# Optimization experiments

Measured on AMD Instinct MI355X. Metric: run time of the kernel, lower is better.

The kernel has to match this reference:

```python
import math
import jax
import jax.numpy as jnp
from jax import lax

D_MODEL = 1024
BATCH = 1
SEQ = 16384
DEPTH = 2

N_EVEN = (DEPTH + 1) // 2
N_ODD = DEPTH // 2
D_FF = 2816
NORM_EPS = 1e-6
MIX_W = D_MODEL // 2

RET_HEADS = 4
RET_DK = MIX_W // RET_HEADS
RET_CHUNK = 128
ROPE_BASE = 10000.0
HEAD_NORM_EPS = 1e-6

SSM_HEAD_DIM = 64
SSM_HEADS = MIX_W // SSM_HEAD_DIM
SSM_GROUPS = 2
SSM_STATE = 64
SSM_CONV = 4
SSM_CHUNK = 128
SSM_XBC = MIX_W + 2 * SSM_GROUPS * SSM_STATE
SSM_NORM_EPS = 1e-5
DT_MIN = 1e-3
DT_MAX = 1e-1

LRU_BLOCKS = 4
LRU_BLOCK = MIX_W // LRU_BLOCKS
LRU_CONV = 4
LRU_C = 8.0

RWKV_HEAD_DIM = 64
RWKV_HEADS = MIX_W // RWKV_HEAD_DIM
DECAY_LORA = 64
ICL_LORA = 64
GATE_LORA = 160
RWKV_COLS = 3 * MIX_W + DECAY_LORA + ICL_LORA + GATE_LORA
RWKV_LN_EPS = 64e-5

AB_IN = 4 * MIX_W + MIX_W + SSM_XBC + SSM_HEADS
AB_SPLITS = (MIX_W, 2 * MIX_W, 3 * MIX_W, 4 * MIX_W, 5 * MIX_W, 5 * MIX_W + SSM_XBC)
CD_IN = 2 * MIX_W + RWKV_COLS
CD_SPLITS = (MIX_W, 2 * MIX_W)
RWKV_SPLITS = (MIX_W, 2 * MIX_W, 3 * MIX_W, 3 * MIX_W + DECAY_LORA, 3 * MIX_W + DECAY_LORA + ICL_LORA)


F32 = jnp.float32


def rms_norm(x, g, eps=NORM_EPS):
    xf = x.astype(F32)
    y = xf * lax.rsqrt(jnp.mean(xf * xf, axis=-1, keepdims=True) + eps)
    return (y * g.astype(F32)).astype(x.dtype)


def swiglu_ffn(h, wg, wu, wd):
    return (jax.nn.silu(h @ wg) * (h @ wu)) @ wd


def causal_dwconv(x, w, b):
    k_width, ch = w.shape
    y = lax.conv_general_dilated(x, w[:, None, :].astype(x.dtype), window_strides=(1,),
                                 padding=[(k_width - 1, 0)],
                                 dimension_numbers=('NWC', 'WIO', 'NWC'),
                                 feature_group_count=ch)
    return y + b


def token_shift(p, mu):
    prev = jnp.pad(p, ((0, 0), (1, 0), (0, 0)))[:, :-1]
    return p + (prev - p) * mu


def rotary(x):
    t_len, d = x.shape[1], x.shape[-1]
    inv_freq = ROPE_BASE ** (-jnp.arange(0, d, 2, dtype=F32) / d)
    ang = jnp.arange(t_len, dtype=F32)[:, None] * inv_freq[None, :]
    cos = jnp.cos(ang)[None, :, None, :]
    sin = jnp.sin(ang)[None, :, None, :]
    x1, x2 = jnp.split(x.astype(F32), 2, axis=-1)
    return jnp.concatenate([x1 * cos - x2 * sin, x2 * cos + x1 * sin], axis=-1)


def retention_chunked(q, k, v):
    bsz, t_len, nh, dk = q.shape
    dv = v.shape[-1]
    c = RET_CHUNK
    nc = t_len // c
    log_g = jnp.log1p(-(2.0 ** (-5.0 - jnp.arange(nh, dtype=F32))))
    q = q.reshape(bsz, nc, c, nh, dk)
    k = k.reshape(bsz, nc, c, nh, dk)
    v = v.reshape(bsz, nc, c, nh, dv)
    pos = jnp.arange(c, dtype=F32)
    rel = pos[:, None] - pos[None, :]
    decay_in = jnp.where(rel >= 0, jnp.exp(jnp.maximum(rel, 0.0)[None] * log_g[:, None, None]), 0.0)
    scores = jnp.einsum('bnihd,bnjhd->bnhij', q, k) * decay_in
    o = jnp.einsum('bnhij,bnjhe->bnihe', scores, v)
    k_to_end = jnp.exp((c - 1 - pos)[:, None] * log_g[None, :])
    kv = jnp.einsum('bnjhd,jh,bnjhe->nbhde', k, k_to_end, v)
    chunk_decay = jnp.exp(c * log_g)[None, :, None, None]

    def step(s, kv_n):
        return s * chunk_decay + kv_n, s

    _, s_prev = lax.scan(step, jnp.zeros((bsz, nh, dk, dv), F32), kv)
    q_from_start = jnp.exp((pos + 1.0)[:, None] * log_g[None, :])
    o = o + jnp.einsum('bnihd,ih,nbhde->bnihe', q, q_from_start, s_prev)
    return o.reshape(bsz, t_len, nh, dv)


def ssd_chunked(xdt, a_dt, bm, cm):
    bsz, t_len, nh, hp = xdt.shape
    ng, ns = bm.shape[-2:]
    hg = nh // ng
    l = SSM_CHUNK
    nc = t_len // l
    x = xdt.reshape(bsz, nc, l, ng, hg, hp)
    bm = bm.reshape(bsz, nc, l, ng, ns)
    cm = cm.reshape(bsz, nc, l, ng, ns)
    a = a_dt.reshape(bsz, nc, l, ng, hg).transpose(0, 3, 4, 1, 2)
    a_cs = jnp.cumsum(a, axis=-1)
    causal = jnp.tril(jnp.ones((l, l), dtype=bool))
    seg = a_cs[..., :, None] - a_cs[..., None, :]
    decay_in = jnp.exp(jnp.where(causal, seg, -jnp.inf))
    cb = jnp.einsum('bclgn,bcsgn->bgcls', cm, bm)
    y_diag = jnp.einsum('bgcls,bghcls,bcsghp->bclghp', cb, decay_in, x)
    decay_to_end = jnp.exp(a_cs[..., -1:] - a_cs)
    chunk_states = jnp.einsum('bclgn,bghcl,bclghp->cbghpn', bm, decay_to_end, x)
    chunk_decay = jnp.exp(a_cs[..., -1]).transpose(3, 0, 1, 2)

    def step(s, inp):
        st, dec = inp
        return s * dec[..., None, None] + st, s

    s0 = jnp.zeros(chunk_states.shape[1:], F32)
    _, s_prev = lax.scan(step, s0, (chunk_states, chunk_decay))
    y_off = jnp.einsum('bclgn,cbghpn,bghcl->bclghp', cm, s_prev, jnp.exp(a_cs))
    return (y_diag + y_off).reshape(bsz, t_len, nh, hp)


def mamba2_mix(z, xbc, dt, conv_w, conv_b, dt_bias, a_log, d_skip, norm_g):
    bsz, t_len, _ = z.shape
    xbc = jax.nn.silu(causal_dwconv(xbc, conv_w, conv_b))
    xs, bm, cm = jnp.split(xbc, (MIX_W, MIX_W + SSM_GROUPS * SSM_STATE), axis=-1)
    dt = jax.nn.softplus(dt + dt_bias.astype(F32))
    a = -jnp.exp(a_log.astype(F32))
    xs = xs.reshape(bsz, t_len, SSM_HEADS, SSM_HEAD_DIM)
    y = ssd_chunked(xs * dt[..., None], dt * a,
                    bm.reshape(bsz, t_len, SSM_GROUPS, SSM_STATE),
                    cm.reshape(bsz, t_len, SSM_GROUPS, SSM_STATE))
    y = y + d_skip.astype(F32)[:, None] * xs
    y = (y.reshape(bsz, t_len, MIX_W) * jax.nn.silu(z)).reshape(bsz, t_len, SSM_GROUPS, MIX_W // SSM_GROUPS)
    y = y * lax.rsqrt(jnp.mean(y * y, axis=-1, keepdims=True) + SSM_NORM_EPS)
    return y.reshape(bsz, t_len, MIX_W) * norm_g.astype(F32)


def mix_ab(h, w_in, conv_w, conv_b, dt_bias, a_log, d_skip, norm_g, w_out):
    bsz, t_len, _ = h.shape
    p = (h @ w_in).astype(F32)
    q, k, v, g, z, xbc, dt = jnp.split(p, AB_SPLITS, axis=-1)
    q = rotary(q.reshape(bsz, t_len, RET_HEADS, RET_DK))
    k = rotary(k.reshape(bsz, t_len, RET_HEADS, RET_DK)) * (RET_DK ** -0.5)
    o = retention_chunked(q, k, v.reshape(bsz, t_len, RET_HEADS, RET_DK))
    o = o * lax.rsqrt(jnp.mean(o * o, axis=-1, keepdims=True) + HEAD_NORM_EPS)
    y_ret = jax.nn.silu(g) * o.reshape(bsz, t_len, MIX_W)
    y_ssm = mamba2_mix(z, xbc, dt, conv_w, conv_b, dt_bias, a_log, d_skip, norm_g)
    y = jnp.concatenate([y_ret, y_ssm], axis=-1).astype(h.dtype)
    return y @ w_out


def rglru_mix(xb, gb, conv_w, conv_b, wa, ba, wx, bx, lam):
    bsz, t_len, _ = xb.shape
    xb = causal_dwconv(xb, conv_w, conv_b)
    xh = xb.reshape(bsz, t_len, LRU_BLOCKS, LRU_BLOCK)
    r = jax.nn.sigmoid(jnp.einsum('btnd,nde->btne', xh, wa) + ba).reshape(bsz, t_len, MIX_W)
    i = jax.nn.sigmoid(jnp.einsum('btnd,nde->btne', xh, wx) + bx).reshape(bsz, t_len, MIX_W)
    log_a = -LRU_C * r * jax.nn.softplus(-lam.astype(F32))
    a = jnp.exp(log_a)
    u = jnp.sqrt(-jnp.expm1(2.0 * log_a)) * (i * xb)

    def combine(left, right):
        a_l, h_l = left
        a_r, h_r = right
        return a_l * a_r, a_r * h_l + h_r

    _, hs = lax.associative_scan(combine, (a, u), axis=1)
    return hs * jax.nn.gelu(gb)


def rwkv7_recurrence(r, w, k, v, kk, b):
    bsz, _, nh, nd = r.shape

    def step(s, inp):
        r_t, w_t, k_t, v_t, kk_t, b_t = inp
        s_kk = jnp.einsum('bhvk,bhk->bhv', s, kk_t)
        s = s * w_t[:, :, None, :] - s_kk[..., None] * b_t[:, :, None, :] + v_t[..., None] * k_t[:, :, None, :]
        return s, jnp.einsum('bhvk,bhk->bhv', s, r_t)

    seq = (r.transpose(1, 0, 2, 3), w.transpose(1, 0, 2, 3), k.transpose(1, 0, 2, 3),
           v.transpose(1, 0, 2, 3), kk.transpose(1, 0, 2, 3), b.transpose(1, 0, 2, 3))
    _, y = lax.scan(step, jnp.zeros((bsz, nh, nd, nd), F32), seq)
    return y.transpose(1, 0, 2, 3)


def rwkv7_mix(p, mu, w0, w2, a0, a2, g2, k_k, k_a, r_k, ln_g, ln_b):
    bsz, t_len, _ = p.shape
    p = token_shift(p, mu)
    r, k, v, wl, al, gl = jnp.split(p, RWKV_SPLITS, axis=-1)
    w = -jax.nn.softplus(-(w0 + jnp.tanh(wl) @ w2)) - 0.5
    decay = jnp.exp(-jnp.exp(w))
    a = jax.nn.sigmoid(a0 + al @ a2)
    g = jax.nn.sigmoid(gl) @ g2

    def heads(t):
        return t.reshape(bsz, t_len, RWKV_HEADS, RWKV_HEAD_DIM)

    kk = heads(k * k_k)
    kk = kk / jnp.maximum(jnp.sqrt(jnp.sum(kk * kk, axis=-1, keepdims=True)), 1e-12)
    k = k * (1.0 + (a - 1.0) * k_a)
    rh, kh, vh = heads(r), heads(k), heads(v)
    y = rwkv7_recurrence(rh, heads(decay), kh, vh, kk, kk * heads(a))
    mean = jnp.mean(y, axis=-1, keepdims=True)
    var = jnp.mean(jnp.square(y - mean), axis=-1, keepdims=True)
    y = ((y - mean) * lax.rsqrt(var + RWKV_LN_EPS)).reshape(bsz, t_len, MIX_W) * ln_g + ln_b
    bonus = jnp.sum(rh * kh * r_k, axis=-1, keepdims=True) * vh
    y = y + bonus.reshape(bsz, t_len, MIX_W)
    return y * g


def mix_cd(h, w_in, lru_conv_w, lru_conv_b, lru_wa, lru_ba, lru_wx, lru_bx, lru_lambda,
           mu, w0, w2, a0, a2, g2, k_k, k_a, r_k, ln_g, ln_b, w_out):
    p = (h @ w_in).astype(F32)
    xb, gb, pr = jnp.split(p, CD_SPLITS, axis=-1)
    y_lru = rglru_mix(xb, gb, lru_conv_w, lru_conv_b, lru_wa, lru_ba, lru_wx, lru_bx, lru_lambda)
    y_rwkv = rwkv7_mix(pr, mu, w0, w2, a0, a2, g2, k_k, k_a, r_k, ln_g, ln_b)
    y = jnp.concatenate([y_lru, y_rwkv], axis=-1).astype(h.dtype)
    return y @ w_out


def setup_inputs(seed: int = 0) -> dict:
    key = jax.random.key(seed)
    keys = iter(jax.random.split(key, 64))

    def normal(shape, scale):
# ... rest of the reference not shown
```

## Files before the change

kernel.hip:

```cpp
#include <hip/hip_runtime.h>
#include <hip/hip_cooperative_groups.h>
#include <cstdio>
#include <cstdint>
namespace cg = cooperative_groups;
namespace pg8 {
#define PG8_LAS __attribute__((address_space(3)))
typedef unsigned short bf16_t;
typedef short bf16x8 __attribute__((ext_vector_type(8)));
typedef float f32x4 __attribute__((ext_vector_type(4)));
typedef unsigned u32x4 __attribute__((ext_vector_type(4)));
constexpr int BM = 256, BK = 64, HALF = 128, HTB = HALF * BK * 2  , STAGE_BYTES = 8 * HTB, NXCD = 8, WGM = 8;

__host__ __device__ __forceinline__ int lds_byte(int r, int c) { const int st = (r >> 4) * 2 + (c >> 5), rr = r & 15, cc = c & 31, ob = rr * 64 + cc * 2; return st * 1024 + (ob ^ (((ob >> 9) & 1) << 5)); }
__host__ __device__ __forceinline__ void stage_rc(int b, int& R, int& C) { const int st = b / 1024, sb = b % 1024, swz = sb ^ (((sb >> 9) & 1) << 5); R = (st >> 1) * 16 + swz / 64; C = (st & 1) * 32 + (swz % 64) / 2; }
__host__ __device__ __forceinline__ int perm32(int rho) { const int n = rho >> 4, i = rho & 15; return 8 * (i >> 2) + 4 * n + (i & 3); }

struct Unit { int pm, pn; };
struct Gemm { const bf16_t* A; const bf16_t* Bt; int M, N, K; };

struct StaticOrder {
    int nM, nN, nwg, G, c;
    __host__ __device__ void init(int M, int N, int G_, int c_) { nM = M / BM; nN = N / BM; nwg = nM * nN; G = G_; c = c_; }
    __host__ __device__ bool next(int i, Unit& u) const {
        const long L = (long)i * G + c; if (L >= nwg) return false;
// ... 96 lines not shown
        }
        if constexpr (ALIGN_EPI) { if (wr == 0) PG8_BAR; }
        if constexpr (!Epi::AFTER_DRAIN) { E(acc, cur, wr, wc, fr, fq); S.done(cur); }
        if (!has_next) break;
#pragma unroll
        for (int a = 0; a < 2; ++a)
#pragma unroll
            for (int b = 0; b < 2; ++b)
#pragma unroll
                for (int m = 0; m < 4; ++m)
#pragma unroll
                    for (int n = 0; n < 2; ++n) acc[a][b][m][n] = (f32x4){0.f, 0.f, 0.f, 0.f};
        cur = nxt; cA = nA; cB = nB; ++ui;
        if constexpr (ALIGN_EPI) { if (wr == 1) PG8_BAR; }
    }
    PG8_WAIT_V(0);
    if constexpr (!ALIGN_EPI) { if (wr == 0) PG8_BAR; }
    PG8_BAR;
    if constexpr (Epi::AFTER_DRAIN) { E.fused(acc, cur, wr, wc, fr, fq, lds, wid, lane); S.done(cur); }
#undef PG8_SA
#undef PG8_SB
#undef PG8_STAGE
#undef PG8_LDA
#undef PG8_LDB
#undef PG8_MMA
#undef PG8_WAIT_V
#undef PG8_WAIT_L
#undef PG8_BAR
#undef PG8_SCHED
}
}

#define LAS __attribute__((address_space(3)))
typedef unsigned short bf16_t;
typedef short bf16x8 __attribute__((ext_vector_type(8)));
typedef float f32x4 __attribute__((ext_vector_type(4)));
typedef float f32x2 __attribute__((ext_vector_type(2)));
typedef unsigned u32x4 __attribute__((ext_vector_type(4)));
typedef unsigned u32x2 __attribute__((ext_vector_type(2)));

constexpr int T = 16384, D = 1024, FF = 2816;
constexpr int P0LD = 3328, P1LD = 2880;
constexpr int C_Q = 0, C_K = 512, C_V = 1024, C_G = 1536, C_Z = 2048, C_XBC = 2560;
constexpr size_t MiB = 1u << 20;
constexpr size_t WS_SSQ = 247 * MiB, WS_DT = 512 * 1024, WS_LRUC = 1 * MiB, WS_CHD = 2 * MiB + 512 * 1024, WS_SMALLW = 3 * MiB;
constexpr size_t WS_WGU1 = 4 * MiB, WS_WD1 = 15 * MiB, WS_WIN = 21 * MiB, WS_WOUT = 28 * MiB, WS_WGU2 = 30 * MiB, WS_WD2 = 41 * MiB;
constexpr size_t WS_XB = 47 * MiB, WS_Y = 79 * MiB, WS_HP = 111 * MiB, WS_ST = 215 * MiB, WS_END = 255 * MiB;
constexpr int LDS_BYTES = 163840;

typedef float f32x2_t __attribute__((ext_vector_type(2)));
typedef __bf16 bf16x2_t __attribute__((ext_vector_type(2)));
__device__ __forceinline__ unsigned pk2(float lo, float hi) { f32x2_t v = {lo, hi}; bf16x2_t b = __builtin_convertvector(v, bf16x2_t); return __builtin_bit_cast(unsigned, b); }
__device__ __forceinline__ unsigned short f2bf(float f) { return (unsigned short)(pk2(f, 0.f) & 0xffffu); }
__device__ __forceinline__ float bflo(unsigned w) { return __uint_as_float(w << 16); }
__device__ __forceinline__ float bfhi(unsigned w) { return __uint_as_float(w & 0xffff0000u); }
__device__ __forceinline__ float bf2f(unsigned short h) { return __uint_as_float(((unsigned)h) << 16); }
__device__ __forceinline__ float frcp(float x) { return __builtin_amdgcn_rcpf(x); }
__device__ __forceinline__ float sigmoidf_(float x) { return frcp(1.f + __expf(-x)); }
__device__ __forceinline__ float siluf_(float x) { return x * frcp(1.f + __expf(-x)); }
__device__ __forceinline__ float softplusf_(float x) { return x > 20.f ? x : log1pf(__expf(x)); }
__device__ __forceinline__ float wave_sum(float v) {
#pragma unroll
    for (int o = 1; o < 64; o <<= 1) v += __shfl_xor(v, o);
    return v;
}
__device__ __forceinline__ f32x4 mma(f32x4 acc, bf16x8 nfrag, bf16x8 mfrag) { return __builtin_amdgcn_mfma_f32_16x16x32_bf16(nfrag, mfrag, acc, 0, 0, 0); }
__device__ __forceinline__ bf16x8 ldf(const LAS bf16_t* base, int stride, int row0, int k0, int lane) { return *(const LAS bf16x8*)(base + (row0 + (lane & 15)) * stride + k0 + 8 * (lane >> 4)); }
__device__ __forceinline__ bf16x8 ldfg(const bf16_t* base, int stride, int row0, int k0, int lane) { return *(const bf16x8*)(base + (size_t)(row0 + (lane & 15)) * stride + k0 + 8 * (lane >> 4)); }
#define F4Z ((f32x4){0.f, 0.f, 0.f, 0.f})
__device__ __forceinline__ float ssq_row(const float* ssq, int row) {
    float s = 0.f;
#pragma unroll
    for (int k = 0; k < 16; ++k) s += ssq[(size_t)k * T + row];
    return s;
}

struct Ctx {
    const float* const* in; float* X; unsigned char* ws; LAS unsigned char* lds;
    int tid, lane, wave, G, bid;
};

__device__ __forceinline__ void tr_item(const float* W, int K, int N, bf16_t* WT, const float* gain, int k0, int n0, int drow0, LAS float* scr, int lane) {
    const int nn = n0 + (lane & 31);
#pragma unroll 8
    for (int i = 0; i < 32; ++i) { const int kk = 2 * i + (lane >> 5); float v = (nn < N) ? W[(size_t)(k0 + kk) * N + nn] : 0.f; if (gain) v *= gain[k0 + kk]; scr[kk * 33 + (lane & 31)] = v; }
    asm volatile("s_waitcnt lgkmcnt(0)" ::: "memory");
    const int c = lane & 7;
#pragma unroll
    for (int j = 0; j < 4; ++j) { const int n = (lane >> 3) + 8 * j; const LAS float* s = scr + (8 * c) * 33 + n;
        u32x4 o; o.x = pk2(s[0 * 33], s[1 * 33]); o.y = pk2(s[2 * 33], s[3 * 33]); o.z = pk2(s[4 * 33], s[5 * 33]); o.w = pk2(s[6 * 33], s[7 * 33]);
        if (n0 + n < N) *(u32x4*)(WT + (size_t)(drow0 + n) * K + k0 + 8 * c) = o; }
    asm volatile("s_waitcnt lgkmcnt(0)" ::: "memory");
}
__device__ __forceinline__ void tr_matrix(const Ctx& C, const float* W, int K, int N, bf16_t* WT, const float* gain, int mode, int& base) {
    LAS float* scr = (LAS float*)(C.lds + C.wave * 8448);
    const int nblk = (N + 31) / 32, nitems = (K / 64) * nblk, gw = C.bid * 8 + C.wave, ngw = C.G * 8;
    int first = (gw - (base % ngw) + ngw) % ngw;
    for (int it = first; it < nitems; it += ngw) {
        const int kb = it / nblk, nb = it % nblk, n0 = 32 * nb;
        const int drow0 = mode == 0 ? n0 : ((n0 >> 7) * 256 + (n0 & 127) + (mode == 2 ? 128 : 0));
        tr_item(W, K, N, WT, gain, 64 * kb, n0, drow0, scr, C.lane);
    }
    base += nitems;
}
__device__ __forceinline__ void convert_weights(const Ctx& C, int layer, int which) {
    int base = 0; unsigned char* ws = C.ws;
    if (which & 1) {
        tr_matrix(C, C.in[2] + (size_t)layer * D * FF, D, FF, (bf16_t*)(ws + WS_WGU1), C.in[1] + layer * D, 1, base);
        tr_matrix(C, C.in[3] + (size_t)layer * D * FF, D, FF, (bf16_t*)(ws + WS_WGU1), C.in[1] + layer * D, 2, base);
        tr_matrix(C, C.in[4] + (size_t)layer * D * FF, FF, D, (bf16_t*)(ws + WS_WD1), nullptr, 0, base);
    }
    if (which & 2) {
        if (layer == 0) { tr_matrix(C, C.in[10], D, 3336, (bf16_t*)(ws + WS_WIN), C.in[5], 0, base); tr_matrix(C, C.in[11], D, D, (bf16_t*)(ws + WS_WOUT), nullptr, 0, base); }
        else            { tr_matrix(C, C.in[18], D, 2848, (bf16_t*)(ws + WS_WIN), C.in[5] + D, 0, base); tr_matrix(C, C.in[19], D, D, (bf16_t*)(ws + WS_WOUT), nullptr, 0, base); }
    }
    if (which & 4) {
        tr_matrix(C, C.in[7] + (size_t)layer * D * FF, D, FF, (bf16_t*)(ws + WS_WGU2), C.in[6] + layer * D, 1, base);
        tr_matrix(C, C.in[8] + (size_t)layer * D * FF, D, FF, (bf16_t*)(ws + WS_WGU2), C.in[6] + layer * D, 2, base);
        tr_matrix(C, C.in[9] + (size_t)layer * D * FF, FF, D, (bf16_t*)(ws + WS_WD2), nullptr, 0, base);
    }
}
__device__ __forceinline__ void tr_small(const Ctx& C, const float* W, int K, int N, bf16_t* WT) {
    for (int idx = C.bid * 512 + C.tid; idx < K * N; idx += C.G * 512) { const int n = idx / K, k = idx % K; WT[idx] = f2bf(W[(size_t)k * N + n]); }
}

struct EpiSwiglu {
    static constexpr bool PERM = true, AFTER_DRAIN = false;
    bf16_t* H; const float* ssq;
    __device__ __forceinline__ void operator()(const f32x4 (&acc)[2][2][4][2], const pg8::Unit& u, int wr, int wc, int fr, int fq) const {
        const int row0 = u.pm * 256 + wr * 64 + fr, col0 = u.pn * 128 + wc * 32 + 8 * fq;
#pragma unroll
        for (int ai = 0; ai < 2; ++ai)
#pragma unroll
            for (int m = 0; m < 4; ++m) {
                const int row = row0 + ai * 128 + m * 16; const float r = rsqrtf(ssq_row(ssq, row) * (1.f / D) + 1e-6f);
                float h[8];
#pragma unroll
                for (int n = 0; n < 2; ++n)
#pragma unroll
                    for (int v = 0; v < 4; ++v) { const float g = acc[ai][0][m][n][v] * r, up = acc[ai][1][m][n][v] * r; h[4 * n + v] = siluf_(g) * up; }
                u32x4 w; w.x = pk2(h[0], h[1]); w.y = pk2(h[2], h[3]); w.z = pk2(h[4], h[5]); w.w = pk2(h[6], h[7]);
                *(u32x4*)(H + (size_t)row * FF + col0) = w;
            }
    }
};
struct EpiResid {
    static constexpr bool PERM = false, AFTER_DRAIN = false;
    float* X; bf16_t* XB; float* ssq_out; float alpha;
    __device__ __forceinline__ void operator()(const f32x4 (&acc)[2][2][4][2], const pg8::Unit& u, int wr, int wc, int fr, int fq) const {
        const int row0 = u.pm * 256 + wr * 64 + fr, col0 = u.pn * 256 + wc * 32 + 4 * fq;
#pragma unroll
        for (int ai = 0; ai < 2; ++ai)
#pragma unroll
            for (int m = 0; m < 4; ++m) {
                const int row = row0 + ai * 128 + m * 16; float s = 0.f;
#pragma unroll
                for (int bj = 0; bj < 2; ++bj)
#pragma unroll
                    for (int n = 0; n < 2; ++n) {
                        const size_t off = (size_t)row * D + col0 + bj * 128 + n * 16;
                        f32x4 x = *(const f32x4*)(X + off); x = x + acc[ai][bj][m][n] * alpha;
                        *(f32x4*)(X + off) = x; u32x2 b; b.x = pk2(x[0], x[1]); b.y = pk2(x[2], x[3]); *(u32x2*)(XB + off) = b;
                        s += (x[0] * x[0] + x[1] * x[1]) + (x[2] * x[2] + x[3] * x[3]);
                    }
                s += __shfl_xor(s, 16); s += __shfl_xor(s, 32);
                if (fq == 0) ssq_out[(size_t)(u.pn * 4 + wc) * T + row] = s;
            }
    }
// ... 327 lines not shown
    for (int et = 0; et < 8; ++et) {
        const int ch = h * 128 + 16 * et + 4 * fq;
        const u32x2 gg = *(const u32x2*)(P + (size_t)(t0 + ii) * P0LD + C_G + ch);
        u32x2 b; b.x = pk2(o[et][0] * rinv * siluf_(bflo(gg.x)), o[et][1] * rinv * siluf_(bfhi(gg.x))); b.y = pk2(o[et][2] * rinv * siluf_(bflo(gg.y)), o[et][3] * rinv * siluf_(bfhi(gg.y)));
        *(u32x2*)(Y + (size_t)(t0 + ii) * D + ch) = b;
    }
    __syncthreads();
}
__device__ __forceinline__ void l0_output(const Ctx& C) {
    for (int u = C.bid; u < 256; u += C.G) mamba_out_unit(C, u >> 1, u & 1);
    for (int u = C.bid; u < 512; u += C.G) ret_out_unit(C, u >> 2, u & 3);
}

constexpr size_t WS_WLOG = WS_ST, WS_AA = WS_ST + 16 * MiB, WS_GG = WS_WGU1, WS_PC = WS_Y, WS_UC = WS_XB;
constexpr size_t WS_LA = WS_LRUC, WS_HC = WS_LRUC + 512 * 1024, WS_HIN = WS_LRUC + 1024 * 1024;
constexpr int SW_WAT = 0, SW_WXT = 65536, SW_W2T = 131072, SW_A2T = 163840, SW_G2T = 196608;
__device__ __forceinline__ bf16_t* gg_row(unsigned char* ws, int t) { return (bf16_t*)(ws + WS_GG) + (size_t)t * 512; }
__device__ __forceinline__ float tanhf_(float x) { return 1.f - 2.f * frcp(1.f + __expf(2.f * x)); }

__device__ __forceinline__ void rwkv_prep(const Ctx& C, int c) {
    const bf16_t* P = (const bf16_t*)(C.ws + WS_HP); const bf16_t* SW = (const bf16_t*)(C.ws + WS_SMALLW);
    bf16_t* WLOG = (bf16_t*)(C.ws + WS_WLOG); bf16_t* AA = (bf16_t*)(C.ws + WS_AA);
    LAS bf16_t* TW = (LAS bf16_t*)C.lds; LAS bf16_t* AL = TW + 64 * 72; LAS bf16_t* SG = AL + 64 * 72;
    const float* mu = C.in[27];
    const int t0 = 64 * c, lane = C.lane, fr = lane & 15, fq = lane >> 4;
    for (int idx = C.tid; idx < 64 * 288; idx += 512) {
        const int tok = idx / 288, cc = idx % 288, col = 2560 + cc, t = t0 + tok;
        const float cur = bf2f(P[(size_t)t * P1LD + col]), prev = t > 0 ? bf2f(P[(size_t)(t - 1) * P1LD + col]) : 0.f;
        const float s = cur + (prev - cur) * mu[col - 1024];
        if (cc < 64) TW[tok * 72 + cc] = f2bf(tanhf_(s)); else if (cc < 128) AL[tok * 72 + cc - 64] = f2bf(s); else SG[tok * 168 + cc - 128] = f2bf(sigmoidf_(s));
    }
    __syncthreads();
    const int n0 = 64 * C.wave;
#pragma unroll 1
    for (int which = 0; which < 2; ++which) {
        const bf16_t* BT = SW + (which == 0 ? SW_W2T : SW_A2T); const LAS bf16_t* AM = which == 0 ? TW : AL;
        const float* bias = which == 0 ? C.in[28] : C.in[30]; bf16_t* O = which == 0 ? WLOG : AA;
#pragma unroll 1
        for (int nt = 0; nt < 4; ++nt) {
            const bf16x8 nf0 = ldfg(BT, 64, n0 + 16 * nt, 0, lane), nf1 = ldfg(BT, 64, n0 + 16 * nt, 32, lane);
            const int n = n0 + 16 * nt + 4 * fq; const f32x4 bv = *(const f32x4*)(bias + n);
#pragma unroll
            for (int mt = 0; mt < 4; ++mt) {
                f32x4 acc = F4Z; acc = mma(acc, nf0, ldf(AM, 72, 16 * mt, 0, lane)); acc = mma(acc, nf1, ldf(AM, 72, 16 * mt, 32, lane));
                float o[4];
#pragma unroll
                for (int v = 0; v < 4; ++v) { const float x = acc[v] + bv[v]; o[v] = which == 0 ? -__expf(-softplusf_(-x) - 0.5f) : sigmoidf_(x); }
                u32x2 b; b.x = pk2(o[0], o[1]); b.y = pk2(o[2], o[3]);
                *(u32x2*)(O + (size_t)(t0 + 16 * mt + fr) * 512 + n) = b;
            }
        }
    }
#pragma unroll 1
    for (int nt = 0; nt < 4; ++nt) {
        bf16x8 nf[5];
#pragma unroll
        for (int k = 0; k < 5; ++k) nf[k] = ldfg(SW + SW_G2T, 160, n0 + 16 * nt, 32 * k, lane);
        const int n = n0 + 16 * nt + 4 * fq;
#pragma unroll
        for (int mt = 0; mt < 4; ++mt) {
            f32x4 acc = F4Z;
#pragma unroll
            for (int k = 0; k < 5; ++k) acc = mma(acc, nf[k], ldf(SG, 168, 16 * mt, 32 * k, lane));
#ifdef GG_CONSTVAL
            acc = (f32x4){0.5f, 0.25f, -0.5f, 1.f};
#endif
            u32x2 b; b.x = pk2(acc[0], acc[1]); b.y = pk2(acc[2], acc[3]);
            *(u32x2*)(gg_row(C.ws, t0 + 16 * mt + fr) + n) = b;
        }
    }
    asm volatile("s_waitcnt vmcnt(0)" ::: "memory");
    __threadfence_block();
    __syncthreads();
}

template <int PASS>
__device__ __forceinline__ void rwkv_chunk(const Ctx& C, int c) {
    const bf16_t* P = (const bf16_t*)(C.ws + WS_HP);
    const bf16_t* WLOG = (const bf16_t*)(C.ws + WS_WLOG); const bf16_t* AA = (const bf16_t*)(C.ws + WS_AA);
    float* PC = (float*)(C.ws + WS_PC); float* UC = (float*)(C.ws + WS_UC); bf16_t* Y = (bf16_t*)(C.ws + WS_Y);
    LAS float* VW = (LAS float*)(C.lds + 40960); LAS float* VKK = VW + 4096; LAS float* VB = VKK + 4096; LAS float* VK = VB + 4096; LAS float* VR = VK + 4096; LAS float* VV = VR + 4096; LAS float* VG = VV + 4096; LAS float* VBON = VG + 4096;
    const int t0 = 64 * c, lane = C.lane, head = C.wave, ch = C.tid;
    const float* mu = C.in[27];
    float SU[64], SP[64];
    if (PASS == 1) {
#pragma unroll
        for (int k = 0; k < 64; ++k) { SU[k] = 0.f; SP[k] = (k == lane) ? 1.f : 0.f; }
    } else {
        const f32x4* src = (const f32x4*)(UC + ((size_t)(c * 8 + head) * 64 + lane) * 64);
#pragma unroll
        for (int k4 = 0; k4 < 16; ++k4) { f32x4 v = src[k4];
#ifdef RW3_ZERO
            v = F4Z;
#endif
            SU[4 * k4] = v[0]; SU[4 * k4 + 1] = v[1]; SU[4 * k4 + 2] = v[2]; SU[4 * k4 + 3] = v[3]; }
    }
    float pr = 0.f, pk = 0.f, pv = 0.f;
    if (t0 > 0) { const bf16_t* row = P + (size_t)(t0 - 1) * P1LD; pr = bf2f(row[1024 + ch]); pk = bf2f(row[1536 + ch]); pv = bf2f(row[2048 + ch]); }
#pragma unroll 1
    for (int sb = 0; sb < 8; ++sb) {
        const float mu_r = mu[ch], mu_k = mu[512 + ch], mu_v = mu[1024 + ch], kkc = C.in[33][ch], kac = C.in[34][ch], rkc = C.in[35][ch];
#pragma unroll 2
        for (int j = 0; j < 8; ++j) {
            const int t = t0 + 8 * sb + j; const bf16_t* row = P + (size_t)t * P1LD;
            const float cr = bf2f(row[1024 + ch]), ck = bf2f(row[1536 + ch]), cv = bf2f(row[2048 + ch]);
            const float rs = cr + (pr - cr) * mu_r, ks = ck + (pk - ck) * mu_k, vs = cv + (pv - cv) * mu_v;
            pr = cr; pk = ck; pv = cv;
#if defined(RW3_CONST) || defined(RW3_CONST_AW)
            const float a = 0.5f, wl = -0.05f;
#else
            const float a = bf2f(AA[(size_t)t * 512 + ch]), wl = bf2f(WLOG[(size_t)t * 512 + ch]);
#endif
            const float kkr = ks * kkc, nrm = wave_sum(kkr * kkr), kk = kkr * rsqrtf(fmaxf(nrm, 1e-24f));
            const float kp = ks * (1.f + (a - 1.f) * kac);
            VW[j * 512 + ch] = __expf(wl); VKK[j * 512 + ch] = kk; VB[j * 512 + ch] = kk * a; VK[j * 512 + ch] = kp;
            VV[j * 512 + ch] = vs;
            if (PASS == 3) { VR[j * 512 + ch] = rs; const float bon = wave_sum(rs * kp * rkc); if (lane == 0) VBON[j * 8 + head] = bon;
#if defined(RW3_CONST) || defined(RW3_CONST_G)
                VG[j * 512 + ch] = 1.f; }
#else
                VG[j * 512 + ch] = bf2f(gg_row(C.ws, t)[ch]); }
#endif
        }
        __syncthreads();
#pragma unroll 1
        for (int j = 0; j < 8; ++j) {
            const LAS f32x4* pw = (const LAS f32x4*)(VW + j * 512 + head * 64); const LAS f32x4* pkk = (const LAS f32x4*)(VKK + j * 512 + head * 64);
            const LAS f32x4* pb = (const LAS f32x4*)(VB + j * 512 + head * 64); const LAS f32x4* pkp = (const LAS f32x4*)(VK + j * 512 + head * 64);
            const LAS f32x4* prr = (const LAS f32x4*)(VR + j * 512 + head * 64);
            float skU = 0.f, skP = 0.f;
            {
                f32x4 q = pkk[0];
#pragma unroll
                for (int k4 = 0; k4 < 16; ++k4) {
                    f32x4 qn = q; if (k4 + 1 < 16) qn = pkk[k4 + 1];
#pragma unroll
                    for (int i = 0; i < 4; ++i) { skU = fmaf(SU[4 * k4 + i], q[i], skU); if (PASS == 1) skP = fmaf(SP[4 * k4 + i], q[i], skP); }
                    q = qn;
                    __builtin_amdgcn_sched_barrier(0);
                }
            }
            const float vv = VV[j * 512 + ch]; float y = 0.f;
            {
                f32x4 w4 = pw[0], b4 = pb[0], k4v = pkp[0], r4 = F4Z; if (PASS == 3) r4 = prr[0];
#pragma unroll
                for (int k4 = 0; k4 < 16; ++k4) {
                    f32x4 nw = w4, nb = b4, nk = k4v, nr = r4;
                    if (k4 + 1 < 16) { nw = pw[k4 + 1]; nb = pb[k4 + 1]; nk = pkp[k4 + 1]; if (PASS == 3) nr = prr[k4 + 1]; }
#pragma unroll
                    for (int i = 0; i < 4; ++i) {
                        const float tt = fmaf(-skU, b4[i], vv * k4v[i]); SU[4 * k4 + i] = fmaf(SU[4 * k4 + i], w4[i], tt);
                        if (PASS == 1) SP[4 * k4 + i] = fmaf(SP[4 * k4 + i], w4[i], -skP * b4[i]);
                        if (PASS == 3) y = fmaf(SU[4 * k4 + i], r4[i], y);
                    }
                    w4 = nw; b4 = nb; k4v = nk; r4 = nr;
                    __builtin_amdgcn_sched_barrier(0);
                }
            }
            if (PASS == 3) {
                const float mean = wave_sum(y) * (1.f / 64.f), d = y - mean, var = wave_sum(d * d) * (1.f / 64.f);
                const float yn = d * rsqrtf(var + 64e-5f) * C.in[36][ch] + C.in[37][ch];
                Y[(size_t)(t0 + 8 * sb + j) * D + 512 + ch] = f2bf((yn + VBON[j * 8 + head] * vv) * VG[j * 512 + ch]);
            }
        }
        __syncthreads();
    }
    if (PASS == 1) {
        f32x4* du = (f32x4*)(UC + ((size_t)(c * 8 + head) * 64 + lane) * 64); f32x4* dp = (f32x4*)(PC + ((size_t)(c * 8 + head) * 64 + lane) * 64);
#pragma unroll
        for (int k4 = 0; k4 < 16; ++k4) { du[k4] = (f32x4){SU[4 * k4], SU[4 * k4 + 1], SU[4 * k4 + 2], SU[4 * k4 + 3]}; dp[k4] = (f32x4){SP[4 * k4], SP[4 * k4 + 1], SP[4 * k4 + 2], SP[4 * k4 + 3]}; }
    }
}

template <int PASS>
__device__ __forceinline__ void lru_chunk(const Ctx& C, int c) {
    const bf16_t* P = (const bf16_t*)(C.ws + WS_HP); const bf16_t* SW = (const bf16_t*)(C.ws + WS_SMALLW); bf16_t* Y = (bf16_t*)(C.ws + WS_Y);
    LAS bf16_t* XC = (LAS bf16_t*)C.lds; LAS bf16_t* LAB = (LAS bf16_t*)(C.lds + 66560);
    const int t0 = 64 * c, lane = C.lane, fr = lane & 15, fq = lane >> 4;
    {
        const int grp = C.tid & 63, seg = C.tid >> 6, ch0 = 8 * grp, r0 = 8 * seg;
        const float* cw = C.in[20]; const float* cb = C.in[21];
        float w0[8], w1[8], w2[8], w3[8], bb[8], x0[8], x1[8], x2[8];
#pragma unroll
        for (int i = 0; i < 8; ++i) { w0[i] = cw[ch0 + i]; w1[i] = cw[512 + ch0 + i]; w2[i] = cw[1024 + ch0 + i]; w3[i] = cw[1536 + ch0 + i]; bb[i] = cb[ch0 + i]; }
        auto ldrow = [&](int t, float (&x)[8]) {
            if (t < 0) {
#pragma unroll
                for (int i = 0; i < 8; ++i) x[i] = 0.f;
            } else {
                const u32x4 a = *(const u32x4*)(P + (size_t)t * P1LD + ch0);
#pragma unroll
                for (int i = 0; i < 4; ++i) { x[2 * i] = bflo(a[i]); x[2 * i + 1] = bfhi(a[i]); }
            }
        };
        ldrow(t0 + r0 - 3, x0); ldrow(t0 + r0 - 2, x1); ldrow(t0 + r0 - 1, x2);
#pragma unroll 1
        for (int row = r0; row < r0 + 8; ++row) {
            float x3[8], v[8]; ldrow(t0 + row, x3);
#pragma unroll
            for (int i = 0; i < 8; ++i) { v[i] = bb[i] + w0[i] * x0[i] + w1[i] * x1[i] + w2[i] * x2[i] + w3[i] * x3[i]; x0[i] = x1[i]; x1[i] = x2[i]; x2[i] = x3[i]; }
            u32x4 w; w.x = pk2(v[0], v[1]); w.y = pk2(v[2], v[3]); w.z = pk2(v[4], v[5]); w.w = pk2(v[6], v[7]);
            *(LAS u32x4*)(XC + row * 520 + ch0) = w;
        }
    }
    __syncthreads();
    const int nb = C.wave >> 1, eh = C.wave & 1, cbase = nb * 128 + 64 * eh;
#pragma unroll 1
    for (int mt = 0; mt < 4; ++mt) {
        bf16x8 mf[4];
#pragma unroll
        for (int k = 0; k < 4; ++k) mf[k] = ldf(XC, 520, 16 * mt, nb * 128 + 32 * k, lane);
        unsigned ur[4][2];
#pragma unroll
        for (int nt = 0; nt < 4; ++nt) {
            f32x4 aa = F4Z, ax = F4Z;
#pragma unroll
            for (int k = 0; k < 4; ++k) {
                aa = mma(aa, ldfg(SW + SW_WAT + nb * 16384, 128, 64 * eh + 16 * nt, 32 * k, lane), mf[k]);
                ax = mma(ax, ldfg(SW + SW_WXT + nb * 16384, 128, 64 * eh + 16 * nt, 32 * k, lane), mf[k]);
            }
            const int chn = cbase + 16 * nt + 4 * fq;
            const f32x4 bav = *(const f32x4*)(C.in[23] + chn), bxv = *(const f32x4*)(C.in[25] + chn), lam = *(const f32x4*)(C.in[26] + chn);
            const u32x2 xw = *(const LAS u32x2*)(XC + (16 * mt + fr) * 520 + chn);
            const float xc[4] = {bflo(xw.x), bfhi(xw.x), bflo(xw.y), bfhi(xw.y)};
            float la[4], uu[4];
#pragma unroll
            for (int v = 0; v < 4; ++v) { const float r = sigmoidf_(aa[v] + bav[v]), ig = sigmoidf_(ax[v] + bxv[v]); la[v] = -8.f * softplusf_(-lam[v]) * r; uu[v] = sqrtf(fmaxf(-expm1f(2.f * la[v]), 0.f)) * ig * xc[v]; }
            *(LAS u32x2*)(LAB + (16 * mt + fr) * 512 + chn) = (u32x2){pk2(la[0], la[1]), pk2(la[2], la[3])};
            ur[nt][0] = pk2(uu[0], uu[1]); ur[nt][1] = pk2(uu[2], uu[3]);
        }
        __syncthreads();
#pragma unroll
        for (int nt = 0; nt < 4; ++nt) *(LAS u32x2*)(XC + (16 * mt + fr) * 520 + cbase + 16 * nt + 4 * fq) = (u32x2){ur[nt][0], ur[nt][1]};
    }
    __syncthreads();
    {
        const int ch = C.tid;
        float* LA = (float*)(C.ws + WS_LA); float* HC = (float*)(C.ws + WS_HC); const float* HIN = (const float*)(C.ws + WS_HIN);
        float h = PASS == 3 ? HIN[c * 512 + ch] : 0.f, sla = 0.f;
#pragma unroll 4
        for (int tok = 0; tok < 64; ++tok) {
            const float la = bf2f(LAB[tok * 512 + ch]), u = bf2f(XC[tok * 520 + ch]);
            h = fmaf(__expf(la), h, u); sla += la;
            if (PASS == 3) {
                const float gb = bf2f(P[(size_t)(t0 + tok) * P1LD + 512 + ch]);
                const float ge = 0.5f * gb * (1.f + tanhf_(0.7978845608028654f * (gb + 0.044715f * gb * gb * gb)));
                Y[(size_t)(t0 + tok) * D + ch] = f2bf(h * ge);
            }
        }
        if (PASS == 1) { LA[c * 512 + ch] = sla; HC[c * 512 + ch] = h; }
    }
    __syncthreads();
}

__device__ __forceinline__ void l1_pass_a(const Ctx& C) {
#ifndef SKIP_PREP
    for (int c = C.bid; c < 256; c += C.G) rwkv_prep(C, c);
#endif
#ifndef SKIP_RW1
    for (int c = C.bid; c < 256; c += C.G) rwkv_chunk<1>(C, c);
#endif
#ifndef SKIP_LRU1
    for (int c = C.bid; c < 256; c += C.G) lru_chunk<1>(C, c);
#endif
}
__device__ __forceinline__ void l1_pass_c(const Ctx& C) {
#ifndef SKIP_RW3
    for (int c = C.bid; c < 256; c += C.G) rwkv_chunk<3>(C, c);
#endif
#ifndef SKIP_LRU3
    for (int c = C.bid; c < 256; c += C.G) lru_chunk<3>(C, c);
#endif
}

__device__ __forceinline__ void l1_middle(const Ctx& C) {
    const float* PC = (const float*)(C.ws + WS_PC); float* UC = (float*)(C.ws + WS_UC);
    const int lane = C.lane;
#ifndef SKIP_MID
    for (int gw = C.bid * 8 + C.wave; gw < 512; gw += C.G * 8) {
        const int head = gw >> 6, row = gw & 63;
        LAS float* SR = (LAS float*)(C.lds + C.wave * 256);
        float s = 0.f; SR[lane] = 0.f;
        float pa[64], pb[64];
#pragma unroll
        for (int i = 0; i < 64; ++i) pa[i] = PC[((size_t)(0 * 8 + head) * 64 + i) * 64 + lane];
        float* ub = UC + ((size_t)head * 64 + row) * 64 + lane;
        float u_cur = ub[0];
#pragma unroll 1
        for (int c = 0; c < 256; c += 2) {
            {
                const float u_nxt = ub[(size_t)(c + 1) * 32768];
#pragma unroll
                for (int i = 0; i < 64; ++i) pb[i] = PC[((size_t)((c + 1) * 8 + head) * 64 + i) * 64 + lane];
                ub[(size_t)c * 32768] = s;
                float a0 = 0.f, a1 = 0.f, a2 = 0.f, a3 = 0.f;
#pragma unroll
                for (int i4 = 0; i4 < 16; ++i4) { const f32x4 s4 = *(const LAS f32x4*)(SR + 4 * i4); a0 = fmaf(s4[0], pa[4 * i4], a0); a1 = fmaf(s4[1], pa[4 * i4 + 1], a1); a2 = fmaf(s4[2], pa[4 * i4 + 2], a2); a3 = fmaf(s4[3], pa[4 * i4 + 3], a3); }
                s = u_cur + ((a0 + a1) + (a2 + a3)); SR[lane] = s; u_cur = u_nxt;
            }
            {
                const int cn = (c + 2 < 256) ? c + 2 : 255;
                const float u_nxt = ub[(size_t)cn * 32768];
#pragma unroll
                for (int i = 0; i < 64; ++i) pa[i] = PC[((size_t)(cn * 8 + head) * 64 + i) * 64 + lane];
                ub[(size_t)(c + 1) * 32768] = s;
                float a0 = 0.f, a1 = 0.f, a2 = 0.f, a3 = 0.f;
#pragma unroll
                for (int i4 = 0; i4 < 16; ++i4) { const f32x4 s4 = *(const LAS f32x4*)(SR + 4 * i4); a0 = fmaf(s4[0], pb[4 * i4], a0); a1 = fmaf(s4[1], pb[4 * i4 + 1], a1); a2 = fmaf(s4[2], pb[4 * i4 + 2], a2); a3 = fmaf(s4[3], pb[4 * i4 + 3], a3); }
                s = u_cur + ((a0 + a1) + (a2 + a3)); SR[lane] = s; u_cur = u_nxt;
            }
        }
    }
#endif
    if (C.bid == (C.G > 64 ? 64 : 0)) {
        const float* LA = (const float*)(C.ws + WS_LA); const float* HC = (const float*)(C.ws + WS_HC); float* HIN = (float*)(C.ws + WS_HIN);
        const int ch = C.tid; float h = 0.f;
        for (int c0 = 0; c0 < 256; c0 += 8) { float la[8], hc[8];
#pragma unroll
            for (int j = 0; j < 8; ++j) { la[j] = LA[(c0 + j) * 512 + ch]; hc[j] = HC[(c0 + j) * 512 + ch]; }
#pragma unroll
            for (int j = 0; j < 8; ++j) { HIN[(c0 + j) * 512 + ch] = h; h = fmaf(__expf(la[j]), h, hc[j]); } }
    }
}

struct Args { const float* in[39]; float* out; unsigned char* ws; int ph_lo, ph_hi; };
constexpr int N_PHASES = 20;

__device__ __forceinline__ void ffn_gu(const Ctx& C, LAS unsigned char* lds, size_t wgu, int site) {
    pg8::Gemm g{(const bf16_t*)(C.ws + WS_XB), (const bf16_t*)(C.ws + wgu), T, 2 * FF, D}; pg8::StaticOrder S; S.init(T, 2 * FF, C.G, C.bid);
    EpiSwiglu E{(bf16_t*)(C.ws + WS_HP), (const float*)(C.ws + WS_SSQ) + (size_t)site * T * 16};
    pg8::gemm_phase<EpiSwiglu, pg8::StaticOrder, true, true>(lds, g, S, E);
}
__device__ __forceinline__ void ffn_down(const Ctx& C, LAS unsigned char* lds, size_t wd, int site_out, float alpha = 0.5f) {
    pg8::Gemm g{(const bf16_t*)(C.ws + WS_HP), (const bf16_t*)(C.ws + wd), T, D, FF}; pg8::StaticOrder S; S.init(T, D, C.G, C.bid);
    EpiResid E{C.X, (bf16_t*)(C.ws + WS_XB), (float*)(C.ws + WS_SSQ) + (size_t)site_out * T * 16, alpha};
    pg8::gemm_phase<EpiResid, pg8::StaticOrder, true, true>(lds, g, S, E);
}
__device__ __forceinline__ void out_proj(const Ctx& C, LAS unsigned char* lds, int site_out) {
    pg8::Gemm g{(const bf16_t*)(C.ws + WS_Y), (const bf16_t*)(C.ws + WS_WOUT), T, D, D}; pg8::StaticOrder S; S.init(T, D, C.G, C.bid);
    EpiResid E{C.X, (bf16_t*)(C.ws + WS_XB), (float*)(C.ws + WS_SSQ) + (size_t)site_out * T * 16, 1.0f};
    pg8::gemm_phase<EpiResid, pg8::StaticOrder, true, true>(lds, g, S, E);
}

__global__ void __launch_bounds__(512) mk_fwd(Args args) {
    extern __shared__ __attribute__((aligned(16))) unsigned char lds_raw[];
    cg::grid_group grid = cg::this_grid();
    Ctx C; C.in = args.in; C.X = args.out; C.ws = args.ws; C.lds = (LAS unsigned char*)lds_raw;
    C.tid = threadIdx.x; C.lane = C.tid & 63; C.wave = __builtin_amdgcn_readfirstlane(C.tid >> 6); C.G = gridDim.x; C.bid = blockIdx.x;
    LAS unsigned char* lds = C.lds;
    const int lo = args.ph_lo, hi = args.ph_hi;
#define IN(k) (lo <= (k) && (k) < hi)
#ifndef REP_MASK
#define REP_MASK 0
#endif
// ... 86 lines not shown
```

Baseline: 3.311 ms.

## Vectorize RWKV state recurrence with packed f32x2 FMAs and batch wave reductions

Stores the per-lane RWKV state as f32x2 pairs and uses packed two-wide FMAs for the key projection and state update, splitting each accumulation into independent partial sums. The token prep loop is restructured to issue all loads first and batch the butterfly shuffle reductions across several tokens. The per-token group-norm output is deferred and computed for eight tokens at once. It also fully unrolls the weight-transpose load loop and the LRU conv row loop to raise memory-level parallelism, and adds probe macros for doubled passes. The cost is higher register pressure and slightly different floating-point summation order.

```diff
diff --git a/kernel.hip b/kernel.hip
--- a/kernel.hip
+++ b/kernel.hip
@@ -202,8 +202,11 @@
 
 __device__ __forceinline__ void tr_item(const float* W, int K, int N, bf16_t* WT, const float* gain, int k0, int n0, int drow0, LAS float* scr, int lane) {
     const int nn = n0 + (lane & 31);
-#pragma unroll 8
-    for (int i = 0; i < 32; ++i) { const int kk = 2 * i + (lane >> 5); float v = (nn < N) ? W[(size_t)(k0 + kk) * N + nn] : 0.f; if (gain) v *= gain[k0 + kk]; scr[kk * 33 + (lane & 31)] = v; }
+    float wv[32];
+#pragma unroll
+    for (int i = 0; i < 32; ++i) { const int kk = 2 * i + (lane >> 5); wv[i] = (nn < N) ? W[(size_t)(k0 + kk) * N + nn] : 0.f; }
+#pragma unroll
+    for (int i = 0; i < 32; ++i) { const int kk = 2 * i + (lane >> 5); float v = wv[i]; if (gain) v *= gain[k0 + kk]; scr[kk * 33 + (lane & 31)] = v; }
     asm volatile("s_waitcnt lgkmcnt(0)" ::: "memory");
     const int c = lane & 7;
 #pragma unroll
@@ -697,10 +700,10 @@
     LAS float* VW = (LAS float*)(C.lds + 40960); LAS float* VKK = VW + 4096; LAS float* VB = VKK + 4096; LAS float* VK = VB + 4096; LAS float* VR = VK + 4096; LAS float* VV = VR + 4096; LAS float* VG = VV + 4096; LAS float* VBON = VG + 4096;
     const int t0 = 64 * c, lane = C.lane, head = C.wave, ch = C.tid;
     const float* mu = C.in[27];
-    float SU[64], SP[64];
+    f32x2 SU[32], SP[32];
     if (PASS == 1) {
 #pragma unroll
-        for (int k = 0; k < 64; ++k) { SU[k] = 0.f; SP[k] = (k == lane) ? 1.f : 0.f; }
+        for (int k = 0; k < 32; ++k) { SU[k] = (f32x2){0.f, 0.f}; SP[k] = (f32x2){(2 * k == lane) ? 1.f : 0.f, (2 * k + 1 == lane) ? 1.f : 0.f}; }
     } else {
         const f32x4* src = (const f32x4*)(UC + ((size_t)(c * 8 + head) * 64 + lane) * 64);
 #pragma unroll
@@ -708,34 +711,42 @@
 #ifdef RW3_ZERO
             v = F4Z;
 #endif
-            SU[4 * k4] = v[0]; SU[4 * k4 + 1] = v[1]; SU[4 * k4 + 2] = v[2]; SU[4 * k4 + 3] = v[3]; }
+            SU[2 * k4] = (f32x2){v[0], v[1]}; SU[2 * k4 + 1] = (f32x2){v[2], v[3]}; }
     }
     float pr = 0.f, pk = 0.f, pv = 0.f;
     if (t0 > 0) { const bf16_t* row = P + (size_t)(t0 - 1) * P1LD; pr = bf2f(row[1024 + ch]); pk = bf2f(row[1536 + ch]); pv = bf2f(row[2048 + ch]); }
 #pragma unroll 1
     for (int sb = 0; sb < 8; ++sb) {
         const float mu_r = mu[ch], mu_k = mu[512 + ch], mu_v = mu[1024 + ch], kkc = C.in[33][ch], kac = C.in[34][ch], rkc = C.in[35][ch];
-#pragma unroll 2
-        for (int j = 0; j < 8; ++j) {
-            const int t = t0 + 8 * sb + j; const bf16_t* row = P + (size_t)t * P1LD;
-            const float cr = bf2f(row[1024 + ch]), ck = bf2f(row[1536 + ch]), cv = bf2f(row[2048 + ch]);
-            const float rs = cr + (pr - cr) * mu_r, ks = ck + (pk - ck) * mu_k, vs = cv + (pv - cv) * mu_v;
-            pr = cr; pk = ck; pv = cv;
-#if defined(RW3_CONST) || defined(RW3_CONST_AW)
-            const float a = 0.5f, wl = -0.05f;
-#else
-            const float a = bf2f(AA[(size_t)t * 512 + ch]), wl = bf2f(WLOG[(size_t)t * 512 + ch]);
-#endif
-            const float kkr = ks * kkc, nrm = wave_sum(kkr * kkr), kk = kkr * rsqrtf(fmaxf(nrm, 1e-24f));
-            const float kp = ks * (1.f + (a - 1.f) * kac);
-            VW[j * 512 + ch] = __expf(wl); VKK[j * 512 + ch] = kk; VB[j * 512 + ch] = kk * a; VK[j * 512 + ch] = kp;
-            VV[j * 512 + ch] = vs;
-            if (PASS == 3) { VR[j * 512 + ch] = rs; const float bon = wave_sum(rs * kp * rkc); if (lane == 0) VBON[j * 8 + head] = bon;
-#if defined(RW3_CONST) || defined(RW3_CONST_G)
-                VG[j * 512 + ch] = 1.f; }
-#else
-                VG[j * 512 + ch] = bf2f(gg_row(C.ws, t)[ch]); }
-#endif
+        constexpr int UF = PASS == 3 ? 8 : 4;
+#pragma unroll 1
+        for (int j0 = 0; j0 < 8; j0 += UF) {
+            float cr[UF], ck[UF], cv[UF], aa[UF], wl[UF], gg[UF];
+#pragma unroll
+            for (int u = 0; u < UF; ++u) {
+                const int t = t0 + 8 * sb + j0 + u; const bf16_t* row = P + (size_t)t * P1LD;
+                ck[u] = bf2f(row[1536 + ch]); cv[u] = bf2f(row[2048 + ch]); aa[u] = bf2f(AA[(size_t)t * 512 + ch]); wl[u] = bf2f(WLOG[(size_t)t * 512 + ch]);
+                if (PASS == 3) { cr[u] = bf2f(row[1024 + ch]); gg[u] = bf2f(gg_row(C.ws, t)[ch]); }
+            }
+            float kkr[UF], kp[UF], nrm[UF], bon[UF], rsv[UF];
+#pragma unroll
+            for (int u = 0; u < UF; ++u) {
+                const float ks = ck[u] + (pk - ck[u]) * mu_k, vs = cv[u] + (pv - cv[u]) * mu_v; pk = ck[u]; pv = cv[u];
+                kkr[u] = ks * kkc; nrm[u] = kkr[u] * kkr[u]; kp[u] = ks * (1.f + (aa[u] - 1.f) * kac);
+                VV[(j0 + u) * 512 + ch] = vs; VK[(j0 + u) * 512 + ch] = kp[u]; VW[(j0 + u) * 512 + ch] = __expf(wl[u]);
+                if (PASS == 3) { rsv[u] = cr[u] + (pr - cr[u]) * mu_r; pr = cr[u]; bon[u] = rsv[u] * kp[u] * rkc; VR[(j0 + u) * 512 + ch] = rsv[u]; VG[(j0 + u) * 512 + ch] = gg[u]; }
+            }
+#pragma unroll
+            for (int o = 1; o < 64; o <<= 1) {
+#pragma unroll
+                for (int u = 0; u < UF; ++u) { nrm[u] += __shfl_xor(nrm[u], o); if (PASS == 3) bon[u] += __shfl_xor(bon[u], o); }
+            }
+#pragma unroll
+            for (int u = 0; u < UF; ++u) {
+                const float kk = kkr[u] * rsqrtf(fmaxf(nrm[u], 1e-24f));
+                VKK[(j0 + u) * 512 + ch] = kk; VB[(j0 + u) * 512 + ch] = kk * aa[u];
+                if (PASS == 3) { if (lane == 0) VBON[(j0 + u) * 8 + head] = bon[u]; }
+            }
         }
         __syncthreads();
 #pragma unroll 1
@@ -743,39 +754,63 @@
             const LAS f32x4* pw = (const LAS f32x4*)(VW + j * 512 + head * 64); const LAS f32x4* pkk = (const LAS f32x4*)(VKK + j * 512 + head * 64);
             const LAS f32x4* pb = (const LAS f32x4*)(VB + j * 512 + head * 64); const LAS f32x4* pkp = (const LAS f32x4*)(VK + j * 512 + head * 64);
             const LAS f32x4* prr = (const LAS f32x4*)(VR + j * 512 + head * 64);
-            float skU = 0.f, skP = 0.f;
+#define LO2(v) __builtin_shufflevector(v, v, 0, 1)
+#define HI2(v) __builtin_shufflevector(v, v, 2, 3)
+#define FMA2(a, b, c) __builtin_elementwise_fma(a, b, c)
+            f32x2 aU0 = {0.f, 0.f}, aU1 = {0.f, 0.f}, aP0 = {0.f, 0.f}, aP1 = {0.f, 0.f};
             {
                 f32x4 q = pkk[0];
 #pragma unroll
-                for (int k4 = 0; k4 < 16; ++k4) {
-                    f32x4 qn = q; if (k4 + 1 < 16) qn = pkk[k4 + 1];
-#pragma unroll
-                    for (int i = 0; i < 4; ++i) { skU = fmaf(SU[4 * k4 + i], q[i], skU); if (PASS == 1) skP = fmaf(SP[4 * k4 + i], q[i], skP); }
+                for (int g = 0; g < 16; ++g) {
+                    f32x4 qn = q; if (g + 1 < 16) qn = pkk[g + 1];
+                    aU0 = FMA2(SU[2 * g], LO2(q), aU0); aU1 = FMA2(SU[2 * g + 1], HI2(q), aU1);
+                    if (PASS == 1) { aP0 = FMA2(SP[2 * g], LO2(q), aP0); aP1 = FMA2(SP[2 * g + 1], HI2(q), aP1); }
                     q = qn;
                     __builtin_amdgcn_sched_barrier(0);
                 }
             }
-            const float vv = VV[j * 512 + ch]; float y = 0.f;
+            const float skU = (aU0[0] + aU0[1]) + (aU1[0] + aU1[1]), skP = (aP0[0] + aP0[1]) + (aP1[0] + aP1[1]);
+            const float vv = VV[j * 512 + ch];
+            const f32x2 nsU = {-skU, -skU}, nsP = {-skP, -skP}, vv2 = {vv, vv};
+            f32x2 y0 = {0.f, 0.f}, y1 = {0.f, 0.f};
             {
-                f32x4 w4 = pw[0], b4 = pb[0], k4v = pkp[0], r4 = F4Z; if (PASS == 3) r4 = prr[0];
-#pragma unroll
-                for (int k4 = 0; k4 < 16; ++k4) {
-                    f32x4 nw = w4, nb = b4, nk = k4v, nr = r4;
-                    if (k4 + 1 < 16) { nw = pw[k4 + 1]; nb = pb[k4 + 1]; nk = pkp[k4 + 1]; if (PASS == 3) nr = prr[k4 + 1]; }
-#pragma unroll
-                    for (int i = 0; i < 4; ++i) {
-                        const float tt = fmaf(-skU, b4[i], vv * k4v[i]); SU[4 * k4 + i] = fmaf(SU[4 * k4 + i], w4[i], tt);
-                        if (PASS == 1) SP[4 * k4 + i] = fmaf(SP[4 * k4 + i], w4[i], -skP * b4[i]);
-                        if (PASS == 3) y = fmaf(SU[4 * k4 + i], r4[i], y);
-                    }
-                    w4 = nw; b4 = nb; k4v = nk; r4 = nr;
+                f32x4 w4 = pw[0], b4 = pb[0], k4 = pkp[0], r4 = F4Z; if (PASS == 3) r4 = prr[0];
+#pragma unroll
+                for (int g = 0; g < 16; ++g) {
+                    f32x4 nw = w4, nb = b4, nk = k4, nr = r4;
+                    if (g + 1 < 16) { nw = pw[g + 1]; nb = pb[g + 1]; nk = pkp[g + 1]; if (PASS == 3) nr = prr[g + 1]; }
+                    SU[2 * g] = FMA2(SU[2 * g], LO2(w4), FMA2(nsU, LO2(b4), vv2 * LO2(k4)));
+                    SU[2 * g + 1] = FMA2(SU[2 * g + 1], HI2(w4), FMA2(nsU, HI2(b4), vv2 * HI2(k4)));
+                    if (PASS == 1) { SP[2 * g] = FMA2(SP[2 * g], LO2(w4), nsP * LO2(b4)); SP[2 * g + 1] = FMA2(SP[2 * g + 1], HI2(w4), nsP * HI2(b4)); }
+                    if (PASS == 3) { y0 = FMA2(SU[2 * g], LO2(r4), y0); y1 = FMA2(SU[2 * g + 1], HI2(r4), y1); }
+                    w4 = nw; b4 = nb; k4 = nk; r4 = nr;
                     __builtin_amdgcn_sched_barrier(0);
                 }
             }
-            if (PASS == 3) {
-                const float mean = wave_sum(y) * (1.f / 64.f), d = y - mean, var = wave_sum(d * d) * (1.f / 64.f);
-                const float yn = d * rsqrtf(var + 64e-5f) * C.in[36][ch] + C.in[37][ch];
-                Y[(size_t)(t0 + 8 * sb + j) * D + 512 + ch] = f2bf((yn + VBON[j * 8 + head] * vv) * VG[j * 512 + ch]);
+            const float y = (y0[0] + y0[1]) + (y1[0] + y1[1]);
+            if (PASS == 3) VKK[j * 512 + ch] = y;
+        }
+        if (PASS == 3) {
+            const float lng = C.in[36][ch], lnb = C.in[37][ch];
+            float y[8], s1[8], s2[8];
+#pragma unroll
+            for (int u = 0; u < 8; ++u) { y[u] = VKK[u * 512 + ch]; s1[u] = y[u]; }
+#pragma unroll
+            for (int o = 1; o < 64; o <<= 1) {
+#pragma unroll
+                for (int u = 0; u < 8; ++u) s1[u] += __shfl_xor(s1[u], o);
+            }
+#pragma unroll
+            for (int u = 0; u < 8; ++u) { y[u] -= s1[u] * (1.f / 64.f); s2[u] = y[u] * y[u]; }
+#pragma unroll
+            for (int o = 1; o < 64; o <<= 1) {
+#pragma unroll
+                for (int u = 0; u < 8; ++u) s2[u] += __shfl_xor(s2[u], o);
+            }
+#pragma unroll
+            for (int u = 0; u < 8; ++u) {
+                const float yn = y[u] * rsqrtf(s2[u] * (1.f / 64.f) + 64e-5f) * lng + lnb;
+                Y[(size_t)(t0 + 8 * sb + u) * D + 512 + ch] = f2bf((yn + VBON[u * 8 + head] * VV[u * 512 + ch]) * VG[u * 512 + ch]);
             }
         }
         __syncthreads();
@@ -783,7 +818,7 @@
     if (PASS == 1) {
         f32x4* du = (f32x4*)(UC + ((size_t)(c * 8 + head) * 64 + lane) * 64); f32x4* dp = (f32x4*)(PC + ((size_t)(c * 8 + head) * 64 + lane) * 64);
 #pragma unroll
-        for (int k4 = 0; k4 < 16; ++k4) { du[k4] = (f32x4){SU[4 * k4], SU[4 * k4 + 1], SU[4 * k4 + 2], SU[4 * k4 + 3]}; dp[k4] = (f32x4){SP[4 * k4], SP[4 * k4 + 1], SP[4 * k4 + 2], SP[4 * k4 + 3]}; }
+        for (int k4 = 0; k4 < 16; ++k4) { du[k4] = (f32x4){SU[2 * k4][0], SU[2 * k4][1], SU[2 * k4 + 1][0], SU[2 * k4 + 1][1]}; dp[k4] = (f32x4){SP[2 * k4][0], SP[2 * k4][1], SP[2 * k4 + 1][0], SP[2 * k4 + 1][1]}; }
     }
 }
 
@@ -809,7 +844,7 @@
             }
         };
         ldrow(t0 + r0 - 3, x0); ldrow(t0 + r0 - 2, x1); ldrow(t0 + r0 - 1, x2);
-#pragma unroll 1
+#pragma unroll
         for (int row = r0; row < r0 + 8; ++row) {
             float x3[8], v[8]; ldrow(t0 + row, x3);
 #pragma unroll
@@ -882,9 +917,15 @@
 __device__ __forceinline__ void l1_pass_c(const Ctx& C) {
 #ifndef SKIP_RW3
     for (int c = C.bid; c < 256; c += C.G) rwkv_chunk<3>(C, c);
+#ifdef PROBE_RW3X2
+    for (int c = C.bid; c < 256; c += C.G) rwkv_chunk<3>(C, c);
+#endif
 #endif
 #ifndef SKIP_LRU3
     for (int c = C.bid; c < 256; c += C.G) lru_chunk<3>(C, c);
+#ifdef PROBE_LRU3X2
+    for (int c = C.bid; c < 256; c += C.G) lru_chunk<3>(C, c);
+#endif
 #endif
 }
 
```

Result: faster. 3.197 ms (-3.4%).
